# Kernel tuning notes

Hardware: AMD Instinct MI355X
Metric: run time of the kernel (lower is better)

## Reference

```python
"""Hybrid parallel-branch decoder trunk (Griffin-style gated merge of four causal token mixers).

Inputs:
  x          (BATCH, SEQ, D_MODEL) float32 residual stream
  norm_g     (DEPTH, D_MODEL)               pre-mixer RMSNorm gains
  w_in       (DEPTH, D_MODEL, IN_COLS)      single combined input projection (all branches + merge gates)
  pool_w     (DEPTH, N_GROUPS, GROUP_W, GROUP_W)  per-group linear map of the pooling mixer
  pool_scale (DEPTH, BRANCH_W)              per-channel scale of the pooling mixer
  conv_w     (DEPTH, CONV_K, BRANCH_W)      depthwise conv (width 31) of the Conformer module
  conv_b     (DEPTH, BRANCH_W)
  conv_ln_g, conv_ln_b (DEPTH, BRANCH_W)    channel LayerNorm after the depthwise conv
  sgu_ln_g, sgu_ln_b   (DEPTH, BRANCH_W)    LayerNorm on the gMLP v half
  sgu_w      (DEPTH, N_GROUPS, CHUNK, CHUNK) per-group causal position-mixing matrices
  sgu_b      (DEPTH, N_GROUPS, CHUNK)       per-position bias of the spatial gating unit
  sc_w       (DEPTH, SHORT_K, BRANCH_W)     depthwise width-3 short conv
  w_branch   (DEPTH, N_BRANCH, BRANCH_W, D_MODEL) per-branch projection to D_MODEL
  w_o        (DEPTH, D_MODEL, D_MODEL)      single output projection after the gated merge
  final_g    (D_MODEL,)                     final RMSNorm gain
Output: (BATCH, SEQ, D_MODEL)
"""
import jax, jax.numpy as jnp
from jax import lax

D_MODEL = 1024
BATCH = 32
SEQ = 2048
DEPTH = 2

N_BRANCH = 4
BRANCH_W = D_MODEL // 2
N_GROUPS = 4
GROUP_W = BRANCH_W // N_GROUPS
POOL_WINDOWS = (2, 4, 8, 16)
CONV_K = 31
SHORT_K = 3
CHUNK = 128
N_PIECES = 12
N_BRANCH_COLS = N_PIECES * BRANCH_W
IN_COLS = N_BRANCH_COLS + N_BRANCH * D_MODEL
RMS_EPS = 1e-6
LN_EPS = 1e-5


def rms_norm(x, g):
    xf = x.astype(jnp.float32)
    y = xf * lax.rsqrt(jnp.mean(xf * xf, axis=-1, keepdims=True) + RMS_EPS)
    return (y * g.astype(jnp.float32)).astype(x.dtype)


def layer_norm(x, g, b):
    xf = x.astype(jnp.float32)
    mu = jnp.mean(xf, axis=-1, keepdims=True)
    var = jnp.mean(jnp.square(xf - mu), axis=-1, keepdims=True)
    y = (xf - mu) * lax.rsqrt(var + LN_EPS)
    return (y * g.astype(jnp.float32) + b.astype(jnp.float32)).astype(x.dtype)


def causal_dwconv(x, w):
    k, c = w.shape
    return lax.conv_general_dilated(
        x, w[:, None, :].astype(x.dtype), window_strides=(1,), padding=[(k - 1, 0)],
        dimension_numbers=("NWC", "WIO", "NWC"), feature_group_count=c)


def pool_mixer(xa, pool_w, pool_scale):
    b, s, _ = xa.shape
    xf = xa.astype(jnp.float32)
    csum = jnp.cumsum(xf, axis=1)
    t = jnp.arange(1, s + 1, dtype=jnp.float32)
    groups = []
    for j, win in enumerate(POOL_WINDOWS):
        cj = csum[..., j * GROUP_W:(j + 1) * GROUP_W]
        prev = jnp.pad(cj, ((0, 0), (win, 0), (0, 0)))[:, :s]
        mean = (cj - prev) / jnp.minimum(t, float(win))[None, :, None]
        groups.append(mean - xf[..., j * GROUP_W:(j + 1) * GROUP_W])
    pooled = jnp.stack(groups, axis=2)
    mixed = jnp.einsum("bsgc,gcd->bsgd", pooled, pool_w.astype(jnp.float32))
    return (mixed.reshape(b, s, BRANCH_W) * pool_scale.astype(jnp.float32)).astype(xa.dtype)


def conformer_conv(a, gb, conv_w, conv_b, ln_g, ln_b):
    y = a * jax.nn.sigmoid(gb)
    y = causal_dwconv(y, conv_w) + conv_b.astype(y.dtype)
    return jax.nn.silu(layer_norm(y, ln_g, ln_b))


def spatial_gating(u, v, ln_g, ln_b, sgu_w, sgu_b):
    b, s, _ = u.shape
    v = layer_norm(v, ln_g, ln_b).reshape(b, s // CHUNK, CHUNK, N_GROUPS, GROUP_W)
    mask = jnp.tril(jnp.ones((CHUNK, CHUNK), dtype=v.dtype))
    ws = sgu_w.astype(v.dtype) * mask[None]
    sp = jnp.einsum("gts,bnsgc->bntgc", ws, v) + sgu_b.T.astype(v.dtype)[None, None, :, :, None]
    return u * sp.reshape(b, s, BRANCH_W)


def short_gated_conv(bg, cg, xs, sc_w):
    return bg * causal_dwconv(cg * xs, sc_w)


def setup_inputs(seed: int = 0) -> dict:
    key = jax.random.key(seed)
    ks = jax.random.split(key, 20)
    f32 = jnp.float32
    nrm = lambda k, shape, scale: jax.random.normal(k, shape, f32) * scale
    return {
        "x": jax.random.normal(ks[0], (BATCH, SEQ, D_MODEL), f32),
        "norm_g": 1.0 + nrm(ks[1], (DEPTH, D_MODEL), 0.02),
        "w_in": nrm(ks[2], (DEPTH, D_MODEL, IN_COLS), D_MODEL ** -0.5),
        "pool_w": nrm(ks[3], (DEPTH, N_GROUPS, GROUP_W, GROUP_W), GROUP_W ** -0.5),
        "pool_scale": 1.0 + nrm(ks[4], (DEPTH, BRANCH_W), 0.02),
        "conv_w": nrm(ks[5], (DEPTH, CONV_K, BRANCH_W), CONV_K ** -0.5),
        "conv_b": nrm(ks[6], (DEPTH, BRANCH_W), 0.01),
        "conv_ln_g": 1.0 + nrm(ks[7], (DEPTH, BRANCH_W), 0.02),
        "conv_ln_b": nrm(ks[8], (DEPTH, BRANCH_W), 0.01),
        "sgu_ln_g": 1.0 + nrm(ks[9], (DEPTH, BRANCH_W), 0.02),
        "sgu_ln_b": nrm(ks[10], (DEPTH, BRANCH_W), 0.01),
        "sgu_w": nrm(ks[11], (DEPTH, N_GROUPS, CHUNK, CHUNK), CHUNK ** -0.5),
        "sgu_b": 1.0 + nrm(ks[12], (DEPTH, N_GROUPS, CHUNK), 0.01),
        "sc_w": nrm(ks[13], (DEPTH, SHORT_K, BRANCH_W), SHORT_K ** -0.5),
        "w_branch": nrm(ks[14], (DEPTH, N_BRANCH, BRANCH_W, D_MODEL), BRANCH_W ** -0.5),
        "w_o": nrm(ks[15], (DEPTH, D_MODEL, D_MODEL), D_MODEL ** -0.5),
        "final_g": 1.0 + nrm(ks[16], (D_MODEL,), 0.02),
    }


def reference(x, norm_g, w_in, pool_w, pool_scale, conv_w, conv_b, conv_ln_g, conv_ln_b,
              sgu_ln_g, sgu_ln_b, sgu_w, sgu_b, sc_w, w_branch, w_o, final_g):
    b, s, d = x.shape
    for l in range(DEPTH):
        h = rms_norm(x, norm_g[l])
        proj = jnp.einsum("bsd,dk->bsk", h, w_in[l].astype(h.dtype))
        (p_x, p_gate, c_a, c_b, c_gate, g_u, g_v, g_gate,
         s_b, s_c, s_x, s_gate) = jnp.split(proj[..., :N_BRANCH_COLS], N_PIECES, axis=-1)
        merge_gates = jax.nn.sigmoid(proj[..., N_BRANCH_COLS:].reshape(b, s, N_BRANCH, d))

        z_pool = pool_mixer(p_x, pool_w[l], pool_scale[l]) * jax.nn.silu(p_gate)
        z_conv = conformer_conv(c_a, c_b, conv_w[l], conv_b[l], conv_ln_g[l], conv_ln_b[l]) * jax.nn.silu(c_gate)
        z_sgu = spatial_gating(g_u, g_v, sgu_ln_g[l], sgu_ln_b[l], sgu_w[l], sgu_b[l]) * jax.nn.silu(g_gate)
        z_sc = short_gated_conv(s_b, s_c, s_x, sc_w[l]) * jax.nn.silu(s_gate)

        z = jnp.stack([z_pool, z_conv, z_sgu, z_sc], axis=2)
        branch_out = jnp.einsum("bsnc,ncd->bsnd", z, w_branch[l].astype(z.dtype))
        merged = jnp.sum(merge_gates * branch_out, axis=2)
        x = x + jnp.einsum("bsd,de->bse", merged, w_o[l].astype(merged.dtype))
    return rms_norm(x, final_g)
```

## Files before the change

### kernel.hip

```cpp
#include <hip/hip_runtime.h>
#include <hip/hip_cooperative_groups.h>
#include <cstdio>
namespace cg = cooperative_groups;

#ifndef MULTI_LAUNCH
#define MULTI_LAUNCH 0
#endif

#ifndef REP_N
#define REP_N 1
#endif
#ifndef REP_A
#define REP_A 1
#endif
#ifndef REP_B
#define REP_B 1
#endif
#ifndef REP_C
#define REP_C 1
#endif
#define REP_M0 1
#define REP_M1 1
#define REP_M2 1
#define REP_M3 1
#define LAS __attribute__((address_space(3)))
typedef unsigned short bf16_t;
typedef short bf16x8 __attribute__((ext_vector_type(8)));
typedef float f32x4 __attribute__((ext_vector_type(4)));
typedef float f32x2 __attribute__((ext_vector_type(2)));
typedef unsigned u32x4 __attribute__((ext_vector_type(4)));
typedef unsigned u32x2 __attribute__((ext_vector_type(2)));

constexpr int DM = 1024, SEQ = 2048, NTOK = 32 * 2048, DEPTH = 2, BWID = 512, INC = 10240, GATE0 = 6144;
constexpr int PP = 6144;
constexpr int NS = 2, TS = NTOK / NS;
constexpr int LDS_BYTES = 139264;
constexpr int VP = 1040;

struct Params {
    const float* in[17];
    float* out;
    unsigned char* ws;
    int ts, ns, ph_lo, ph_hi;
    unsigned long long o_win, o_wb, o_wo, o_pw, o_sw, o_h, o_z, o_bar, o_proj;
};

__device__ __forceinline__ int otid() { int t = threadIdx.x; asm volatile("" : "+v"(t)); return t; }
__device__ __forceinline__ unsigned cvt_pk_bf16(float lo, float hi) { unsigned r; asm volatile("v_cvt_pk_bf16_f32 %0, %1, %2" : "=v"(r) : "v"(lo), "v"(hi)); return r; }
__device__ __forceinline__ bf16_t f2bf(float f) { unsigned u = __float_as_uint(f); u += 0x7FFFu + ((u >> 16) & 1u); return (bf16_t)(u >> 16); }
__device__ __forceinline__ void unpack8(const u32x4 v, float (&f)[8]) {
    f[0] = __uint_as_float(v.x << 16); f[1] = __uint_as_float(v.x & 0xffff0000u); f[2] = __uint_as_float(v.y << 16); f[3] = __uint_as_float(v.y & 0xffff0000u);
    f[4] = __uint_as_float(v.z << 16); f[5] = __uint_as_float(v.z & 0xffff0000u); f[6] = __uint_as_float(v.w << 16); f[7] = __uint_as_float(v.w & 0xffff0000u);
}
__device__ __forceinline__ u32x4 pack8(const float (&f)[8]) { u32x4 r; r.x = cvt_pk_bf16(f[0], f[1]); r.y = cvt_pk_bf16(f[2], f[3]); r.z = cvt_pk_bf16(f[4], f[5]); r.w = cvt_pk_bf16(f[6], f[7]); return r; }
__device__ __forceinline__ void unpack4(const u32x2 v, float (&f)[4]) { f[0] = __uint_as_float(v.x << 16); f[1] = __uint_as_float(v.x & 0xffff0000u); f[2] = __uint_as_float(v.y << 16); f[3] = __uint_as_float(v.y & 0xffff0000u); }
__device__ __forceinline__ float sigm(float x) { return __builtin_amdgcn_rcpf(1.0f + __expf(-x)); }
__device__ __forceinline__ float silu(float x) { return x * sigm(x); }
__device__ __forceinline__ void load8f(const float* p, float (&f)[8]) { const f32x4 a = *(const f32x4*)p, b = *(const f32x4*)(p + 4); f[0] = a[0]; f[1] = a[1]; f[2] = a[2]; f[3] = a[3]; f[4] = b[0]; f[5] = b[1]; f[6] = b[2]; f[7] = b[3]; }
__device__ __forceinline__ float wave_sum(float v) {
#pragma unroll
    for (int o = 32; o >= 1; o >>= 1) v += __shfl_xor(v, o);
    return v;
}
__device__ __forceinline__ u32x2 tr_read(unsigned lds_addr) { u32x2 r; asm volatile("ds_read_b64_tr_b16 %0, %1\n\ts_waitcnt lgkmcnt(0)" : "=&v"(r) : "v"(lds_addr) : "memory"); return r; }

namespace pg8 {
constexpr int BM = 256, BK = 64, HALF = 128, HTB = HALF * BK * 2, STAGE_BYTES = 8 * HTB, NXCD = 8, WGM = 8;
__device__ __forceinline__ int lds_byte(int r, int c) { const int st = (r >> 4) * 2 + (c >> 5), rr = r & 15, cc = c & 31, ob = rr * 64 + cc * 2; return st * 1024 + (ob ^ (((ob >> 9) & 1) << 5)); }
__device__ __forceinline__ void stage_rc(int b, int& R, int& C) { const int st = b / 1024, sb = b % 1024, swz = sb ^ (((sb >> 9) & 1) << 5); R = (st >> 1) * 16 + swz / 64; C = (st & 1) * 32 + (swz % 64) / 2; }
__device__ __forceinline__ int perm32(int rho) { const int n = rho >> 4, i = rho & 15; return 8 * (i >> 2) + 4 * n + (i & 3); }

struct Unit { int pm, pn, br; };
struct Gemm { const bf16_t* A; const bf16_t* Bt; };

template <int NM, int NN, int NBR>
struct Order {
    int G, c;
    __device__ __forceinline__ bool next(int i, Unit& u) const {
        constexpr int nwg = NM * NN;
        const int ti = i / NBR;
        const long L = (long)ti * G + c; if (L >= nwg) return false;
        int wgid = (int)L; { constexpr int q = nwg / NXCD, r = nwg % NXCD; const int xcd = wgid % NXCD, off = wgid / NXCD; wgid = (xcd < r ? xcd * (q + 1) : r * (q + 1) + (xcd - r) * q) + off; }
        constexpr int nig = WGM * NN; const int gid = wgid / nig, fm = gid * WGM, gsz = (NM - fm) < WGM ? (NM - fm) : WGM;
        u.pm = fm + ((wgid % nig) % gsz); u.pn = (wgid % nig) / gsz; u.br = i % NBR; return true;
    }
    __device__ __forceinline__ void brow(const Unit& u, int& r0, int& r1) const { r0 = u.pn * BM; r1 = r0 + HALF; }
};
struct OrderA : Order<TS / 256, INC / 256, 1> {
    __device__ __forceinline__ void brow(const Unit& u, int& r0, int& r1) const {
        const int pn = u.pn;
        if (pn < 8) { const int pc = pn >> 1; const int piece = (pc == 0) ? 0 : (pc == 1) ? 1 : (pc == 2) ? 4 : 6; r0 = piece * 512 + (pn & 1) * 256; r1 = r0 + HALF; }
        else if (pn < 24) { const int q = (pn - 8) >> 2, sub = (pn - 8) & 3; const int pa = (q == 0) ? 2 : (q == 1) ? 9 : (q == 2) ? 8 : 5, pb = (q == 0) ? 3 : (q == 1) ? 10 : (q == 2) ? 11 : 7;
            r0 = pa * 512 + HALF * sub; r1 = pb * 512 + HALF * sub; }
        else { r0 = pn * BM; r1 = r0 + HALF; }
    }
};

struct EpiProj {
    static constexpr bool PERM = true;
    static __device__ __forceinline__ bool zero_after(const Unit&) { return true; }
    bf16_t* O; bf16_t* G;
    __device__ __forceinline__ void operator()(f32x4 (&acc)[2][2][4][2], const Unit& u, int wr, int wc, int fr_, int fq) const {
        int fr = fr_; asm volatile("" : "+v"(fr));
        if (u.pn < 8) {
            const int pc = u.pn >> 1; const int slot = (pc == 0) ? 0 : (pc == 1) ? 1 : (pc == 2) ? 3 : 5;
            const int row0 = u.pm * BM + wr * 64 + fr, col0 = (u.pn & 1) * BM + wc * 32 + 8 * fq;
            bf16_t* Op = O + (size_t)slot * TS * BWID;
#pragma unroll
            for (int ai = 0; ai < 2; ++ai)
#pragma unroll
                for (int m = 0; m < 4; ++m) { bf16_t* rowp = Op + (size_t)(row0 + ai * HALF + m * 16) * BWID + col0;
#pragma unroll
                    for (int bj = 0; bj < 2; ++bj) { const f32x4 v0 = acc[ai][bj][m][0], v1 = acc[ai][bj][m][1];
                        u32x4 w; w.x = cvt_pk_bf16(v0[0], v0[1]); w.y = cvt_pk_bf16(v0[2], v0[3]); w.z = cvt_pk_bf16(v1[0], v1[1]); w.w = cvt_pk_bf16(v1[2], v1[3]);
                        __builtin_nontemporal_store(w, (u32x4*)(rowp + bj * HALF)); } }
        } else if (u.pn < GATE0 / BM) {
            const int q = (u.pn - 8) >> 2, sub = (u.pn - 8) & 3; const int slot = (q == 0) ? 2 : (q == 1) ? 7 : (q == 2) ? 6 : 4;
            const int row0 = u.pm * BM + wr * 64 + fr, col0 = sub * HALF + wc * 32 + 8 * fq;
            bf16_t* Op = O + (size_t)slot * TS * BWID;
// ... 56 lines not shown
                        fd[0] = (float)(d & 0xffu); fd[1] = (float)((d >> 8) & 0xffu); fd[2] = (float)((d >> 16) & 0xffu); fd[3] = (float)(d >> 24);
#pragma unroll
                        for (int j = 0; j < 4; ++j) acc[ai][bj][m][n][j] *= fc[j] * (lastb ? (1.0f / 255.0f) : __builtin_amdgcn_rcpf(fd[j]));
                    }
                    if (lastb) { const f32x4 v0 = acc[ai][bj][m][0], v1 = acc[ai][bj][m][1];
                        u32x4 w; w.x = cvt_pk_bf16(v0[0], v0[1]); w.y = cvt_pk_bf16(v0[2], v0[3]); w.z = cvt_pk_bf16(v1[0], v1[1]); w.w = cvt_pk_bf16(v1[2], v1[3]);
                        *(u32x4*)(merged + ((size_t)u.pm * BM + lrow0 + ai * HALF + m * 16) * DM + u.pn * BM + lcol0 + bj * HALF) = w; }
                }
    }
};
struct EpiRes {
    static constexpr bool PERM = false;
    static __device__ __forceinline__ bool zero_after(const Unit&) { return true; }
    const float* res; float* C; int ldc;
    __device__ __forceinline__ void operator()(const f32x4 (&acc)[2][2][4][2], const Unit& u, int wr, int wc, int fr_, int fq) const {
        int fr = fr_; asm volatile("" : "+v"(fr));
        const int row0 = u.pm * BM + wr * 64 + fr, col0 = u.pn * BM + wc * 32 + 4 * fq;
#pragma unroll
        for (int ai = 0; ai < 2; ++ai)
#pragma unroll
            for (int m = 0; m < 4; ++m) { const size_t off = (size_t)(row0 + ai * HALF + m * 16) * ldc + col0;
                f32x4 rv[2][2];
#pragma unroll
                for (int bj = 0; bj < 2; ++bj)
#pragma unroll
                    for (int n = 0; n < 2; ++n) rv[bj][n] = *(const f32x4*)(res + off + bj * HALF + n * 16);
#pragma unroll
                for (int bj = 0; bj < 2; ++bj)
#pragma unroll
                    for (int n = 0; n < 2; ++n) *(f32x4*)(C + off + bj * HALF + n * 16) = acc[ai][bj][m][n] + rv[bj][n]; }
    }
};

template <int K, size_t A_BR, size_t B_BR, class Epi, class Sched>
__device__ __forceinline__ void gemm_phase(LAS unsigned char* lds, const Gemm g, const Sched& S, const Epi& E) {
    const int tid = otid(), wid = __builtin_amdgcn_readfirstlane(tid >> 6), lane = tid & 63, wr = wid >> 2, wc = wid & 3, fr = lane & 15, fq = lane >> 4;
    constexpr int nt = K / BK;
    unsigned voffA[2], voffB[2];
#pragma unroll
    for (int i = 0; i < 2; ++i) { int R, C; stage_rc(tid * 16 + i * 8192, R, C); const int Rb = Epi::PERM ? ((R & ~31) + perm32(R & 31)) : R;
        voffA[i] = (unsigned)(R * K + C) * 2u; voffB[i] = (unsigned)(Rb * K + C) * 2u; }
    constexpr size_t kstep = (size_t)(BK * 2);
    constexpr size_t hstep = (size_t)HALF * K * 2;
    constexpr size_t tstep = 2 * hstep;
    const unsigned ldsw = (unsigned)wid * 1024u;
    const int aoff = lds_byte(wr * 64 + fr, fq * 8), boff = lds_byte(wc * 32 + fr, fq * 8);
#define PG8_SA(b, h) (((b) * 2 + (h)) * HTB)
#define PG8_SB(b, h) ((4 + (b) * 2 + (h)) * HTB)
#define PG8_STAGE(bufoff, gbase, voff) do { _Pragma("unroll") for (int _i = 0; _i < 2; ++_i) \
        __builtin_amdgcn_global_load_lds((const unsigned*)((const char*)(gbase) + (voff)[_i]), (LAS unsigned*)(lds + (bufoff) + ldsw + _i * 8192), 16, 0, 0); } while (0)
#define PG8_LDA(dst, b, h) do { _Pragma("unroll") for (int m = 0; m < 4; ++m) _Pragma("unroll") for (int k = 0; k < 2; ++k) dst[m][k] = *(const LAS bf16x8*)(lds + PG8_SA(b, h) + aoff + m * 2048 + k * 1024); } while (0)
#define PG8_LDB(dst, b, h) do { _Pragma("unroll") for (int n = 0; n < 2; ++n) _Pragma("unroll") for (int k = 0; k < 2; ++k) dst[n][k] = *(const LAS bf16x8*)(lds + PG8_SB(b, h) + boff + n * 2048 + k * 1024); } while (0)
#define PG8_MMA(ai, bj, At, Bt) do { __builtin_amdgcn_s_setprio(1); _Pragma("unroll") for (int m = 0; m < 4; ++m) _Pragma("unroll") for (int n = 0; n < 2; ++n) _Pragma("unroll") for (int k = 0; k < 2; ++k) \
        acc[ai][bj][m][n] = __builtin_amdgcn_mfma_f32_16x16x32_bf16(Bt[n][k], At[m][k], acc[ai][bj][m][n], 0, 0, 0); __builtin_amdgcn_s_setprio(0); } while (0)
#define PG8_WAIT_V(n) asm volatile("s_waitcnt vmcnt(" #n ")" ::: "memory")
#define PG8_WAIT_L(n) asm volatile("s_waitcnt lgkmcnt(" #n ")" ::: "memory")
#define PG8_BAR __builtin_amdgcn_s_barrier()
#define PG8_SCHED __builtin_amdgcn_sched_barrier(0)
    Unit cur, nxt; int ui = 0;
    if (!S.next(0, cur)) return;
    f32x4 acc[2][2][4][2];
#pragma unroll
    for (int a = 0; a < 2; ++a)
#pragma unroll
        for (int b = 0; b < 2; ++b)
#pragma unroll
            for (int m = 0; m < 4; ++m)
#pragma unroll
                for (int n = 0; n < 2; ++n) acc[a][b][m][n] = (f32x4){0.f, 0.f, 0.f, 0.f};
    bf16x8 At[4][2], B0[2][2], B1[2][2];
    const char* cA = (const char*)g.A + (size_t)cur.pm * tstep + (size_t)cur.br * A_BR; int rb0, rb1; S.brow(cur, rb0, rb1);
    const char* cB = (const char*)g.Bt + (size_t)rb0 * (K * 2) + (size_t)cur.br * B_BR; const char* cBh = (const char*)g.Bt + (size_t)rb1 * (K * 2) + (size_t)cur.br * B_BR;
    PG8_STAGE(PG8_SB(0, 0), cB, voffB); PG8_STAGE(PG8_SA(0, 0), cA, voffA); PG8_STAGE(PG8_SB(0, 1), cBh, voffB); PG8_STAGE(PG8_SA(0, 1), cA + hstep, voffA);
    if (wr == 1) PG8_BAR;
    PG8_WAIT_V(4); PG8_BAR;
    PG8_STAGE(PG8_SB(1, 0), cB + kstep, voffB); PG8_STAGE(PG8_SA(1, 0), cA + kstep, voffA); PG8_STAGE(PG8_SB(1, 1), cBh + kstep, voffB);
    PG8_WAIT_V(6); PG8_BAR;
    for (;;) {
        const bool has_next = S.next(ui + 1, nxt);
        const char* nA = has_next ? (const char*)g.A + (size_t)nxt.pm * tstep + (size_t)nxt.br * A_BR : cA; int rn0 = 0, rn1 = 0; if (has_next) S.brow(nxt, rn0, rn1);
        const char* nB = has_next ? (const char*)g.Bt + (size_t)rn0 * (K * 2) + (size_t)nxt.br * B_BR : cB; const char* nBh = has_next ? (const char*)g.Bt + (size_t)rn1 * (K * 2) + (size_t)nxt.br * B_BR : cBh;
        for (int t = 0; t < nt; t += 2) {
            const bool last = (t == nt - 2);
            const char* a1 = cA + (size_t)(t + 1) * kstep;
            const char* a2 = last ? nA : cA + (size_t)(t + 2) * kstep; const char* b2 = last ? nB : cB + (size_t)(t + 2) * kstep; const char* b2h = last ? nBh : cBh + (size_t)(t + 2) * kstep;
            const char* a3 = a2 + kstep; const char* b3 = b2 + kstep; const char* b3h = b2h + kstep;
            PG8_LDB(B0, 0, 0); PG8_SCHED; PG8_LDA(At, 0, 0); PG8_STAGE(PG8_SA(1, 1), a1 + hstep, voffA);
            PG8_WAIT_L(8); PG8_BAR; PG8_WAIT_L(0); PG8_MMA(0, 0, At, B0); PG8_BAR; PG8_SCHED;
            PG8_LDB(B1, 0, 1); PG8_STAGE(PG8_SB(0, 0), b2, voffB);
            PG8_BAR; PG8_WAIT_L(0); PG8_MMA(0, 1, At, B1); PG8_BAR;
            PG8_LDA(At, 0, 1); PG8_STAGE(PG8_SA(0, 0), a2, voffA);
            PG8_BAR; PG8_WAIT_L(0); PG8_MMA(1, 0, At, B0); PG8_BAR; PG8_SCHED;
            PG8_STAGE(PG8_SB(0, 1), b2h, voffB);
            PG8_WAIT_V(6); PG8_BAR; PG8_MMA(1, 1, At, B1); PG8_BAR;
            PG8_LDB(B0, 1, 0); PG8_SCHED; PG8_LDA(At, 1, 0); PG8_STAGE(PG8_SA(0, 1), a2 + hstep, voffA);
            PG8_WAIT_L(8); PG8_BAR; PG8_WAIT_L(0); PG8_MMA(0, 0, At, B0); PG8_BAR; PG8_SCHED;
            PG8_LDB(B1, 1, 1); PG8_STAGE(PG8_SB(1, 0), b3, voffB);
            PG8_BAR; PG8_WAIT_L(0); PG8_MMA(0, 1, At, B1); PG8_BAR;
            PG8_LDA(At, 1, 1); PG8_STAGE(PG8_SA(1, 0), a3, voffA);
            PG8_BAR; PG8_WAIT_L(0); PG8_MMA(1, 0, At, B0); PG8_BAR; PG8_SCHED;
            PG8_STAGE(PG8_SB(1, 1), b3h, voffB);
            PG8_WAIT_V(6); PG8_BAR; PG8_MMA(1, 1, At, B1); PG8_BAR;
        }
        E(acc, cur, wr, wc, fr, fq);
        if (!has_next) break;
        if (Epi::zero_after(cur))
#pragma unroll
        for (int a = 0; a < 2; ++a)
#pragma unroll
            for (int b = 0; b < 2; ++b)
#pragma unroll
                for (int m = 0; m < 4; ++m)
#pragma unroll
// ... 70 lines not shown
        ss = wave_sum(ss);
        const float r = rsqrtf(ss * (1.0f / 1024.0f) + 1e-6f);
#pragma unroll
        for (int i = 0; i < 2; ++i) { float o[8];
#pragma unroll
            for (int j = 0; j < 8; ++j) o[j] = v[i][j] * r * gv[i][j];
            *(u32x4*)(h + (size_t)row * DM + 512 * i + 8 * lane) = pack8(o); }
    }
}
__device__ void phase_norm_final(float* __restrict__ x, const float* __restrict__ g, int rows) {
    const int tid = otid(), lane = tid & 63, w = tid >> 6;
    float gv[2][8];
    load8f(g + 8 * lane, gv[0]); load8f(g + 512 + 8 * lane, gv[1]);
    for (int row = blockIdx.x * 8 + w; row < rows; row += gridDim.x * 8) {
        float* xr = x + (size_t)row * DM + 8 * lane;
        float v[2][8]; load8f(xr, v[0]); load8f(xr + 512, v[1]);
        float ss = 0.f;
#pragma unroll
        for (int i = 0; i < 2; ++i)
#pragma unroll
            for (int j = 0; j < 8; ++j) ss += v[i][j] * v[i][j];
        ss = wave_sum(ss);
        const float r = rsqrtf(ss * (1.0f / 1024.0f) + 1e-6f);
#pragma unroll
        for (int i = 0; i < 2; ++i) {
            f32x4 a, b;
#pragma unroll
            for (int j = 0; j < 4; ++j) { a[j] = v[i][j] * r * gv[i][j]; b[j] = v[i][4 + j] * r * gv[i][4 + j]; }
            *(f32x4*)(xr + 512 * i) = a; *(f32x4*)(xr + 512 * i + 4) = b; }
    }
}

#define PO(k) ((size_t)(k) * TS * BWID)
__device__ void mix_sc(const Params& p, int l, const bf16_t* __restrict__ proj, bf16_t* __restrict__ z3, int r0, int pos0) {
    const int tid = otid(), lane = tid & 63, w = tid >> 6, c0 = lane * 8;
    const float* scw = p.in[13] + (size_t)l * 3 * BWID + c0;
    float w0[8], w1[8], w2[8]; load8f(scw, w0); load8f(scw + BWID, w1); load8f(scw + 2 * BWID, w2);
    const int r = r0 + 16 * w, pos = pos0 + 16 * w;
    const bf16_t* bgp = proj + PO(6) + c0; const bf16_t* cxp = proj + PO(7) + c0;
    u32x4 vb[16], vc[18];
    vc[0] = (u32x4){0u, 0u, 0u, 0u}; vc[1] = vc[0];
    if (pos > 0) { vc[0] = *(const u32x4*)(cxp + (size_t)(r - 2) * BWID); vc[1] = *(const u32x4*)(cxp + (size_t)(r - 1) * BWID); }
#pragma unroll
    for (int jj = 0; jj < 16; ++jj) { vb[jj] = *(const u32x4*)(bgp + (size_t)(r + jj) * BWID); vc[2 + jj] = *(const u32x4*)(cxp + (size_t)(r + jj) * BWID); }
    float p2[8], p1[8];
    unpack8(vc[0], p2); unpack8(vc[1], p1);
#pragma unroll
    for (int jj = 0; jj < 16; ++jj) {
        float b[8], cur[8], o[8]; unpack8(vb[jj], b); unpack8(vc[2 + jj], cur);
#pragma unroll
        for (int j = 0; j < 8; ++j) { o[j] = b[j] * (w0[j] * p2[j] + w1[j] * p1[j] + w2[j] * cur[j]); p2[j] = p1[j]; p1[j] = cur[j]; }
        *(u32x4*)(z3 + (size_t)(r + jj) * BWID + c0) = pack8(o);
    }
}

__device__ void mix_conv(const Params& p, int l, const bf16_t* __restrict__ proj, bf16_t* __restrict__ z1, int r0, int pos0, LAS unsigned char* lds) {
    const int tid = otid(), lane = tid & 63, w = tid >> 6, c0 = lane * 8;
    LAS unsigned char* Y = lds; LAS unsigned char* W = lds + 94 * VP;
    const float* cw = p.in[5] + (size_t)l * 31 * BWID;
    for (int i = tid; i < 31 * 64; i += 512) { const int k = i >> 6, cgp = i & 63; float f[8]; load8f(cw + k * BWID + cgp * 8, f); *(LAS u32x4*)(W + k * 1024 + cgp * 16) = pack8(f); }
    float bias[8], lng[8], lnb[8];
    load8f(p.in[6] + (size_t)l * BWID + c0, bias); load8f(p.in[7] + (size_t)l * BWID + c0, lng); load8f(p.in[8] + (size_t)l * BWID + c0, lnb);
    for (int q = 0; q < 2; ++q) {
        const int tr = r0 + 64 * q, tp = pos0 + 64 * q;
        __syncthreads();
        {
            u32x4 la[12];
#pragma unroll
            for (int i = 0; i < 12; ++i) { const int row = 12 * w + i; const bool valid = (row < 94) && (tp - 30 + row >= 0);
                la[i] = (u32x4){0u, 0u, 0u, 0u};
                if (valid) la[i] = *(const u32x4*)(proj + (size_t)(tr - 30 + row) * BWID + PO(2) + c0); }
#pragma unroll
            for (int i = 0; i < 12; ++i) { const int row = 12 * w + i; if (row < 94) *(LAS u32x4*)(Y + row * VP + lane * 16) = la[i]; }
        }
        __syncthreads();
        u32x4 gtv[8];
#pragma unroll
        for (int j = 0; j < 8; ++j) gtv[j] = *(const u32x4*)(proj + (size_t)(tr + 8 * w + j) * BWID + PO(3) + c0);
        float acc[8][8];
#pragma unroll
        for (int j = 0; j < 8; ++j)
#pragma unroll
            for (int c = 0; c < 8; ++c) acc[j][c] = bias[c];
#pragma unroll 1
        for (int k = 0; k < 31; ++k) {
            float wv[8]; unpack8(*(const LAS u32x4*)(W + k * 1024 + lane * 16), wv);
#pragma unroll
            for (int j = 0; j < 8; ++j) { float yv[8]; unpack8(*(const LAS u32x4*)(Y + (8 * w + j + k) * VP + lane * 16), yv);
#pragma unroll
                for (int c = 0; c < 8; ++c) acc[j][c] += wv[c] * yv[c]; }
        }
#pragma unroll
        for (int j = 0; j < 8; ++j) {
            float s = 0.f, ss = 0.f;
#pragma unroll
            for (int c = 0; c < 8; ++c) { s += acc[j][c]; ss += acc[j][c] * acc[j][c]; }
            s = wave_sum(s); ss = wave_sum(ss);
            const float mean = s * (1.0f / 512.0f); const float var = fmaxf(ss * (1.0f / 512.0f) - mean * mean, 0.f); const float rstd = rsqrtf(var + 1e-5f);
            const int row = tr + 8 * w + j;
            float gt[8], o[8]; unpack8(gtv[j], gt);
#pragma unroll
            for (int c = 0; c < 8; ++c) { const float v = (acc[j][c] - mean) * rstd * lng[c] + lnb[c]; o[c] = silu(v) * silu(gt[c]); }
            *(u32x4*)(z1 + (size_t)row * BWID + c0) = pack8(o);
        }
    }
}

__device__ __forceinline__ u32x4 sel4(bool c, const u32x4 a, const u32x4 b) { u32x4 r; r.x = c ? a.x : b.x; r.y = c ? a.y : b.y; r.z = c ? a.z : b.z; r.w = c ? a.w : b.w; return r; }

__device__ void mix_pool(const Params& p, int l, const bf16_t* __restrict__ proj, bf16_t* __restrict__ z0, int r0, int pos0, LAS unsigned char* lds) {
    const int tid = otid(), lane = tid & 63, w = tid >> 6, c0 = lane * 8;
    LAS unsigned char* P = lds;
    {
        const int g4 = lane >> 4, win = 2 << g4;
        const int r = r0 + 16 * w, pos = pos0 + 16 * w;
        u32x4 R[32];
#pragma unroll
        for (int i = 0; i < 16; ++i) { R[i] = (u32x4){0u, 0u, 0u, 0u}; if (pos > 0) R[i] = *(const u32x4*)(proj + (size_t)(r - 16 + i) * BWID + c0); }
#pragma unroll
        for (int i = 0; i < 16; ++i) R[16 + i] = *(const u32x4*)(proj + (size_t)(r + i) * BWID + c0);
        float S[8];
#pragma unroll
        for (int j = 0; j < 8; ++j) S[j] = 0.f;
#pragma unroll
        for (int i = 1; i <= 16; ++i) { float x[8]; unpack8(R[16 - i], x); const float mk = (i <= win) ? 1.0f : 0.0f;
#pragma unroll
            for (int j = 0; j < 8; ++j) S[j] += mk * x[j]; }
#pragma unroll
        for (int jj = 0; jj < 16; ++jj) {
            const int ps = pos + jj; float xv[8], xo[8], o[8];
            unpack8(R[16 + jj], xv);
            const u32x4 ro = sel4(g4 < 2, sel4(g4 == 0, R[16 + jj - 2], R[16 + jj - 4]), sel4(g4 == 2, R[16 + jj - 8], R[jj]));
            unpack8(ro, xo);
            const int cnt = (ps + 1 < win) ? ps + 1 : win; const float inv = 1.0f / (float)cnt;
#pragma unroll
            for (int j = 0; j < 8; ++j) { S[j] += xv[j] - xo[j]; o[j] = S[j] * inv - xv[j]; }
            *(LAS u32x4*)(P + (16 * w + jj) * VP + lane * 16) = pack8(o);
        }
    }
    __syncthreads();
    {
        const int g = w >> 1, fr = lane & 15, fq = lane >> 4;
        const bf16_t* pwT = (const bf16_t*)(p.ws + p.o_pw) + (size_t)(l * 4 + g) * 128 * 128;
// ... 1 lines not shown
#pragma unroll
        for (int tt = 0; tt < 8; ++tt)
#pragma unroll
            for (int dt = 0; dt < 4; ++dt) gtv[tt][dt] = *(const u32x2*)(proj + (size_t)(r0 + 16 * tt + fr) * BWID + PO(1) + 64 * w + 16 * dt + 4 * fq);
        bf16x8 A[4][4];
#pragma unroll
        for (int dt = 0; dt < 4; ++dt)
#pragma unroll
            for (int kk = 0; kk < 4; ++kk) A[dt][kk] = *(const bf16x8*)(pwT + (size_t)(64 * (w & 1) + 16 * dt + fr) * 128 + 32 * kk + 8 * fq);
        const float* psc = p.in[4] + (size_t)l * BWID;
        f32x4 sc[4];
#pragma unroll
        for (int dt = 0; dt < 4; ++dt) sc[dt] = *(const f32x4*)(psc + 64 * w + 16 * dt + 4 * fq);
#pragma unroll
        for (int tt = 0; tt < 8; ++tt) {
            bf16x8 Bf[4];
#pragma unroll
            for (int kk = 0; kk < 4; ++kk) Bf[kk] = *(const LAS bf16x8*)(P + (16 * tt + fr) * VP + (128 * g + 32 * kk + 8 * fq) * 2);
            f32x4 acc[4];
#pragma unroll
            for (int dt = 0; dt < 4; ++dt) { acc[dt] = (f32x4){0.f, 0.f, 0.f, 0.f};
#pragma unroll
                for (int kk = 0; kk < 4; ++kk) acc[dt] = __builtin_amdgcn_mfma_f32_16x16x32_bf16(A[dt][kk], Bf[kk], acc[dt], 0, 0, 0); }
            const int row = r0 + 16 * tt + fr;
#pragma unroll
            for (int dt = 0; dt < 4; ++dt) { const int d = 64 * w + 16 * dt + 4 * fq;
                float gt[4]; unpack4(gtv[tt][dt], gt);
                u32x2 o; o.x = cvt_pk_bf16(acc[dt][0] * sc[dt][0] * silu(gt[0]), acc[dt][1] * sc[dt][1] * silu(gt[1])); o.y = cvt_pk_bf16(acc[dt][2] * sc[dt][2] * silu(gt[2]), acc[dt][3] * sc[dt][3] * silu(gt[3]));
                *(u32x2*)(z0 + (size_t)row * BWID + d) = o; }
        }
    }
}

__device__ void mix_sgu(const Params& p, int l, const bf16_t* __restrict__ proj, bf16_t* __restrict__ z2, int r0, LAS unsigned char* lds) {
    const int tid = otid(), lane = tid & 63, w = tid >> 6, c0 = lane * 8;
    LAS unsigned char* V = lds;
    {
        float lng[8], lnb[8]; load8f(p.in[9] + (size_t)l * BWID + c0, lng); load8f(p.in[10] + (size_t)l * BWID + c0, lnb);
        u32x4 R[16];
#pragma unroll
        for (int jj = 0; jj < 16; ++jj) R[jj] = *(const u32x4*)(proj + (size_t)(r0 + 16 * w + jj) * BWID + PO(5) + c0);
#pragma unroll
        for (int jj = 0; jj < 16; ++jj) {
            float x[8], o[8]; unpack8(R[jj], x);
            float s = 0.f, ss = 0.f;
#pragma unroll
            for (int c = 0; c < 8; ++c) { s += x[c]; ss += x[c] * x[c]; }
            s = wave_sum(s); ss = wave_sum(ss);
            const float mean = s * (1.0f / 512.0f); const float var = fmaxf(ss * (1.0f / 512.0f) - mean * mean, 0.f); const float rstd = rsqrtf(var + 1e-5f);
#pragma unroll
            for (int c = 0; c < 8; ++c) o[c] = (x[c] - mean) * rstd * lng[c] + lnb[c];
            *(LAS u32x4*)(V + (16 * w + jj) * VP + lane * 16) = pack8(o);
        }
    }
    __syncthreads();
    {
        const int g = w >> 1, fr = lane & 15, fq = lane >> 4;
        const unsigned vbase = (unsigned)(size_t)V;
        bf16x8 A[4][4];
#pragma unroll
        for (int ct = 0; ct < 4; ++ct)
#pragma unroll
            for (int kk = 0; kk < 4; ++kk) {
                const unsigned a = vbase + (unsigned)((32 * kk + 8 * fq + (fr >> 2)) * VP + (64 * w + 16 * ct + 4 * (fr & 3)) * 2);
                const u32x2 lo = tr_read(a), hi = tr_read(a + 4 * VP);
                u32x4 t; t.x = lo.x; t.y = lo.y; t.z = hi.x; t.w = hi.y;
                A[ct][kk] = __builtin_bit_cast(bf16x8, t);
// ... 2 lines not shown
        const float* sb = p.in[12] + (size_t)(l * 4 + g) * 128;
#pragma unroll
        for (int hb = 0; hb < 2; ++hb) {
            u32x2 uu[4][4]; bf16x8 Wf[4][4]; float bias[4];
#pragma unroll
            for (int t4 = 0; t4 < 4; ++t4) { const int tt = hb * 4 + t4; const bf16_t* pr = proj + (size_t)(r0 + 16 * tt + fr) * BWID + 64 * w + 4 * fq;
#pragma unroll
                for (int ct = 0; ct < 4; ++ct) uu[t4][ct] = *(const u32x2*)(pr + PO(4) + 16 * ct);
#pragma unroll
                for (int kk = 0; kk < 4; ++kk) if (kk < (tt >> 1) + 1) Wf[t4][kk] = *(const bf16x8*)(swm + (size_t)(16 * tt + fr) * 128 + 32 * kk + 8 * fq);
                bias[t4] = sb[16 * tt + fr]; }
#pragma unroll
            for (int t4 = 0; t4 < 4; ++t4) { const int tt = hb * 4 + t4;
                f32x4 acc[4];
#pragma unroll
                for (int ct = 0; ct < 4; ++ct) acc[ct] = (f32x4){0.f, 0.f, 0.f, 0.f};
#pragma unroll
                for (int kk = 0; kk < 4; ++kk) if (kk < (tt >> 1) + 1) {
#pragma unroll
                    for (int ct = 0; ct < 4; ++ct) acc[ct] = __builtin_amdgcn_mfma_f32_16x16x32_bf16(A[ct][kk], Wf[t4][kk], acc[ct], 0, 0, 0); }
                const int row = r0 + 16 * tt + fr;
#pragma unroll
                for (int ct = 0; ct < 4; ++ct) { const int c = 64 * w + 16 * ct + 4 * fq;
                    float u[4]; unpack4(uu[t4][ct], u);
                    u32x2 o; o.x = cvt_pk_bf16(u[0] * (acc[ct][0] + bias[t4]), u[1] * (acc[ct][1] + bias[t4])); o.y = cvt_pk_bf16(u[2] * (acc[ct][2] + bias[t4]), u[3] * (acc[ct][3] + bias[t4]));
                    *(u32x2*)(z2 + (size_t)row * BWID + c) = o; }
            }
        }
    }
}

__device__ void phase_mix(const Params& p, int l, const bf16_t* proj, bf16_t* z, LAS unsigned char* lds) {
    constexpr int nchunk = TS / 128;
    constexpr size_t zs = (size_t)TS * BWID;
    for (int i = blockIdx.x; i < 4 * nchunk; i += gridDim.x) {
        const int br = i / nchunk, j = i % nchunk, r0 = j * 128, pos0 = (j & 15) * 128;
        if (br == 0) for (int rr = 0; rr < REP_M0; ++rr) { mix_pool(p, l, proj, z, r0, pos0, lds); __syncthreads(); }
        else if (br == 1) for (int rr = 0; rr < REP_M1; ++rr) { mix_conv(p, l, proj, z + zs, r0, pos0, lds); __syncthreads(); }
        else if (br == 2) for (int rr = 0; rr < REP_M2; ++rr) { mix_sgu(p, l, proj, z + 2 * zs, r0, lds); __syncthreads(); }
        else for (int rr = 0; rr < REP_M3; ++rr) { mix_sc(p, l, proj, z + 3 * zs, r0, pos0); __syncthreads(); }
    }
}

#define XB_TMO      128
#define XB_XCNT(j)  (256  + 64 * (j))
#define XB_XSUB(j)  (1280 + 64 * (j))
#define XB_XGEN(j)  (2304 + 64 * (j))
#define XB_TOP      3328
#define XB_TOPGEN   3392
#define XCD_BAR_WORDS 3456
#define XB_SPIN_CAP (1u << 20)
__device__ __forceinline__ unsigned xb_ld(unsigned* p)              { return __hip_atomic_load(p, __ATOMIC_RELAXED, __HIP_MEMORY_SCOPE_AGENT); }
__device__ __forceinline__ unsigned xb_add(unsigned* p, unsigned v) { return __hip_atomic_fetch_add(p, v, __ATOMIC_RELAXED, __HIP_MEMORY_SCOPE_AGENT); }
__device__ __forceinline__ unsigned xb_xcc_id() { return (unsigned)__builtin_amdgcn_s_getreg((3 << 11) | 20) & 0xFu; }
#define XB_SPIN(cond, bar) do { unsigned _sp = 0; while (cond) { __builtin_amdgcn_s_sleep(1); \
    if ((++_sp & 255u) == 0u) { if (xb_ld(&(bar)[XB_TMO])) break; if (_sp > XB_SPIN_CAP) { atomicAdd(&(bar)[XB_TMO], 1u); break; } } } } while (0)
struct XcdBarrier { unsigned* bar; unsigned x; volatile LAS unsigned* st; };
__device__ __forceinline__ XcdBarrier xcd_barrier_post(unsigned* bar, volatile LAS unsigned* st) {
    XcdBarrier b; b.bar = bar; b.x = xb_xcc_id(); b.st = st;
    if (threadIdx.x == 0) (void)xb_add(&bar[XB_XCNT(b.x)], 1u);
    return b;
}
__device__ __forceinline__ void xcd_barrier_complete(unsigned* bar, unsigned x, unsigned& nloc, unsigned& nx) {
    const unsigned G = gridDim.x * gridDim.y * gridDim.z;
    unsigned sum, cnt, mine, sp = 0u;
    for (;;) {
        sum = 0u; cnt = 0u; mine = 0u;
#pragma unroll
        for (unsigned j = 0; j < 16; ++j) { const unsigned c = xb_ld(&bar[XB_XCNT(j)]); sum += c; cnt += (c > 0u) ? 1u : 0u; mine = (j == x) ? c : mine; }
        if (sum == G) break;
        __builtin_amdgcn_s_sleep(1);
        if ((++sp & 255u) == 0u) { if (xb_ld(&bar[XB_TMO])) break; if (sp > XB_SPIN_CAP) { atomicAdd(&bar[XB_TMO], 1u); break; } }
    }
// ... 14 lines not shown
            asm volatile("s_waitcnt vmcnt(0)" ::: "memory");
            const unsigned og = xb_add(&bar[XB_TOP], 1u);
            const unsigned tg = og / nx;
            if (og + 1u == (tg + 1u) * nx) xb_add(&bar[XB_TOPGEN], 1u);
            else XB_SPIN(xb_ld(&bar[XB_TOPGEN]) == tg, bar);
            __builtin_amdgcn_fence(__ATOMIC_ACQUIRE, "agent");
            xb_add(&bar[XB_XGEN(b.x)], 1u);
            asm volatile("s_waitcnt vmcnt(0)" ::: "memory");
        } else {
            XB_SPIN(xb_ld(&bar[XB_XGEN(b.x)]) == gen, bar);
            __builtin_amdgcn_fence(__ATOMIC_ACQUIRE, "agent");
            asm volatile("s_waitcnt vmcnt(0)" ::: "memory");
        }
    }
    __syncthreads();
}

__global__ void __launch_bounds__(512) mk_forward(Params p) {
    extern __shared__ __attribute__((aligned(16))) unsigned char lds_raw[];
    LAS unsigned char* lds = (LAS unsigned char*)lds_raw;
    cg::grid_group grid = cg::this_grid();
    volatile LAS unsigned* stw = (volatile LAS unsigned*)(lds + LDS_BYTES - 16);
    if (threadIdx.x == 0) { stw[0] = 0u; stw[1] = 0u; }
    __syncthreads();
    const XcdBarrier xbar = xcd_barrier_post((unsigned*)(p.ws + p.o_bar), stw);
    int ph = 0;
#define PHASE_ON (ph >= p.ph_lo && ph < p.ph_hi)
#ifndef XSYNC
#define XSYNC 0
#endif
#define PHASE_END do { if (PHASE_ON && ph + 1 < p.ph_hi) { if (ph == 0) grid.sync(); else xcd_barrier(xbar); for (int xs = 0; xs < XSYNC; ++xs) xcd_barrier(xbar); } ++ph; } while (0)
    constexpr int ts = TS;
    bf16_t* win = (bf16_t*)(p.ws + p.o_win); bf16_t* wb = (bf16_t*)(p.ws + p.o_wb); bf16_t* wo = (bf16_t*)(p.ws + p.o_wo);
    bf16_t* h0 = (bf16_t*)(p.ws + p.o_h); bf16_t* z = (bf16_t*)(p.ws + p.o_z); bf16_t* proj = (bf16_t*)(p.ws + p.o_proj);

    if (PHASE_ON) phase_prep(p, lds);
    PHASE_END;
#pragma unroll 1
    for (int l = 0; l < DEPTH; ++l) {
        const float* xin = (l == 0) ? p.in[0] : p.out;
#pragma unroll 1
        for (int s = 0; s < NS; ++s) {
            const size_t tok0 = (size_t)s * ts;
            bf16_t* h = h0 + tok0 * DM; bf16_t* merged = h;
            if (l > 0) { if (PHASE_ON) phase_norm_bf16(xin + tok0 * DM, p.in[1] + (size_t)l * DM, h, ts);
                PHASE_END; }
            if (PHASE_ON) for (int rep = 0; rep < REP_A; ++rep) { pg8::Gemm g{h, win + (size_t)l * DM * INC}; pg8::OrderA S; S.G = (int)gridDim.x; S.c = (int)blockIdx.x; pg8::EpiProj E{proj, proj + (size_t)8 * TS * BWID}; pg8::gemm_phase<DM, 0, 0>(lds, g, S, E); }
            PHASE_END;
            if (PHASE_ON) for (int rep = 0; rep < REP_B; ++rep) phase_mix(p, l, proj, z, lds);
            PHASE_END;
            if (PHASE_ON) for (int rep = 0; rep < REP_C; ++rep) { pg8::Gemm g{z, wb + (size_t)l * 4 * BWID * DM}; pg8::Order<TS / 256, DM / 256, 4> S{(int)gridDim.x, (int)blockIdx.x};
                pg8::EpiGate E{proj + (size_t)8 * TS * BWID, merged}; pg8::gemm_phase<BWID, (size_t)TS * BWID * 2, (size_t)BWID * DM * 2>(lds, g, S, E); }
            PHASE_END;
            if (PHASE_ON) { pg8::Gemm g{merged, wo + (size_t)l * DM * DM}; pg8::Order<TS / 256, DM / 256, 1> S{(int)gridDim.x, (int)blockIdx.x};
                pg8::EpiRes E{xin + tok0 * DM, p.out + tok0 * DM, DM}; pg8::gemm_phase<DM, 0, 0>(lds, g, S, E); }
            PHASE_END;
        }
    }
    if (PHASE_ON) phase_norm_final(p.out, p.in[16], NTOK);
    PHASE_END;
}

extern "C" void kernel_launch(void* const* d_in, const int* in_sizes, int n_in, void* d_out, int out_size, void* d_ws, size_t ws_size, hipStream_t stream) {
    static int grid = 0;
    if (grid == 0) {
        int dev = 0, cus = 0, per_cu = 0;
        hipGetDevice(&dev); hipDeviceGetAttribute(&cus, hipDeviceAttributeMultiprocessorCount, dev);
        if (hipFuncSetAttribute((const void*)mk_forward, hipFuncAttributeMaxDynamicSharedMemorySize, LDS_BYTES) != hipSuccess) { fprintf(stderr, "hipFuncSetAttribute failed\n"); grid = -1; return; }
        if (hipOccupancyMaxActiveBlocksPerMultiprocessor(&per_cu, (const void*)mk_forward, 512, LDS_BYTES) != hipSuccess || per_cu < 1) { fprintf(stderr, "occupancy query: %d\n", per_cu); per_cu = 1; }
        (void)hipGetLastError();
        grid = cus * per_cu;
    }
    if (grid < 0) return;
    Params p{};
    for (int i = 0; i < 17; ++i) p.in[i] = (const float*)d_in[i];
    p.out = (float*)d_out; p.ws = (unsigned char*)d_ws;
    p.ns = NS; p.ts = TS;
    size_t o = 0;
    p.o_win = o; o += (size_t)DEPTH * DM * INC * 2;
    p.o_wb = o; o += (size_t)DEPTH * 4 * BWID * DM * 2;
    p.o_wo = o; o += (size_t)DEPTH * DM * DM * 2;
    p.o_pw = o; o += (size_t)DEPTH * 4 * 128 * 128 * 2;
    p.o_sw = o; o += (size_t)DEPTH * 4 * 128 * 128 * 2;
    p.o_bar = o; o += 16384;
    p.o_h = o; o += (size_t)NTOK * DM * 2;
    p.o_z = o; o += 4 * (size_t)p.ts * BWID * 2;
    p.o_proj = o; o += (size_t)p.ts * (8 * BWID * 2 + 4096);
    if (o > ws_size) { fprintf(stderr, "kernel_launch: workspace too small: need %zu, have %zu\n", o, ws_size); return; }
    const int nph = 1 + NS * 4 + (DEPTH - 1) * NS * 5 + 1;
    if (hipMemsetAsync((char*)d_ws + p.o_bar, 0, 16384, stream) != hipSuccess) { fprintf(stderr, "kernel_launch: memset failed\n"); return; }
#if MULTI_LAUNCH
    for (int ph = 0; ph < nph; ++ph) { p.ph_lo = ph; p.ph_hi = ph + 1; hipLaunchKernelGGL(mk_forward, dim3(grid), dim3(512), LDS_BYTES, stream, p); }
#else
    p.ph_lo = 0; p.ph_hi = nph;
    void* args[] = {&p};
    hipError_t e = hipLaunchCooperativeKernel((const void*)mk_forward, dim3(grid), dim3(512), args, LDS_BYTES, stream);
    if (e != hipSuccess) fprintf(stderr, "cooperative launch failed: %s (grid %d)\n", hipGetErrorString(e), grid);
#endif
}
```

Measured before the change: 4.701 ms.

## Process all tokens in one slab and write mixer outputs in place into proj

Drops the two-slab token split so each layer runs as one set of phases over all tokens, which halves the number of grid barriers. The separate z buffer is removed: mixer outputs are written into dead slots of the proj buffer, and the branch GEMM reads its A operand from those slots through a per-branch offset (OrderC::aoff). This shrinks the workspace footprint, but the larger working set per phase may reduce L2/MALL locality, and in-place reuse relies on those slots being dead once the mixers read them. The __restrict__ qualifiers are also removed from the mixer functions because proj and z now alias.

```diff
diff --git a/kernel.hip b/kernel.hip
--- a/kernel.hip
+++ b/kernel.hip
@@ -33,7 +33,7 @@
 
 constexpr int DM = 1024, SEQ = 2048, NTOK = 32 * 2048, DEPTH = 2, BWID = 512, INC = 10240, GATE0 = 6144;
 constexpr int PP = 6144;
-constexpr int NS = 2, TS = NTOK / NS;
+constexpr int NS = 1, TS = NTOK / NS;
 constexpr int LDS_BYTES = 139264;
 constexpr int VP = 1040;
 
@@ -85,6 +85,10 @@
         u.pm = fm + ((wgid % nig) % gsz); u.pn = (wgid % nig) / gsz; u.br = i % NBR; return true;
     }
     __device__ __forceinline__ void brow(const Unit& u, int& r0, int& r1) const { r0 = u.pn * BM; r1 = r0 + HALF; }
+    __device__ __forceinline__ size_t aoff(const Unit&) const { return 0; }
+};
+struct OrderC : Order<TS / 256, DM / 256, 4> {
+    __device__ __forceinline__ size_t aoff(const Unit& u) const { const int slot = (u.br == 0) ? 1 : (u.br == 1) ? 3 : (u.br == 2) ? 4 : 6; return (size_t)slot * TS * BWID * 2; }
 };
 struct OrderA : Order<TS / 256, INC / 256, 1> {
     __device__ __forceinline__ void brow(const Unit& u, int& r0, int& r1) const {
@@ -207,7 +211,7 @@
     }
 };
 
-template <int K, size_t A_BR, size_t B_BR, class Epi, class Sched>
+template <int K, size_t B_BR, class Epi, class Sched>
 __device__ __forceinline__ void gemm_phase(LAS unsigned char* lds, const Gemm g, const Sched& S, const Epi& E) {
     const int tid = otid(), wid = __builtin_amdgcn_readfirstlane(tid >> 6), lane = tid & 63, wr = wid >> 2, wc = wid & 3, fr = lane & 15, fq = lane >> 4;
     constexpr int nt = K / BK;
@@ -244,7 +248,7 @@
 #pragma unroll
                 for (int n = 0; n < 2; ++n) acc[a][b][m][n] = (f32x4){0.f, 0.f, 0.f, 0.f};
     bf16x8 At[4][2], B0[2][2], B1[2][2];
-    const char* cA = (const char*)g.A + (size_t)cur.pm * tstep + (size_t)cur.br * A_BR; int rb0, rb1; S.brow(cur, rb0, rb1);
+    const char* cA = (const char*)g.A + (size_t)cur.pm * tstep + S.aoff(cur); int rb0, rb1; S.brow(cur, rb0, rb1);
     const char* cB = (const char*)g.Bt + (size_t)rb0 * (K * 2) + (size_t)cur.br * B_BR; const char* cBh = (const char*)g.Bt + (size_t)rb1 * (K * 2) + (size_t)cur.br * B_BR;
     PG8_STAGE(PG8_SB(0, 0), cB, voffB); PG8_STAGE(PG8_SA(0, 0), cA, voffA); PG8_STAGE(PG8_SB(0, 1), cBh, voffB); PG8_STAGE(PG8_SA(0, 1), cA + hstep, voffA);
     if (wr == 1) PG8_BAR;
@@ -253,7 +257,7 @@
     PG8_WAIT_V(6); PG8_BAR;
     for (;;) {
         const bool has_next = S.next(ui + 1, nxt);
-        const char* nA = has_next ? (const char*)g.A + (size_t)nxt.pm * tstep + (size_t)nxt.br * A_BR : cA; int rn0 = 0, rn1 = 0; if (has_next) S.brow(nxt, rn0, rn1);
+        const char* nA = has_next ? (const char*)g.A + (size_t)nxt.pm * tstep + S.aoff(nxt) : cA; int rn0 = 0, rn1 = 0; if (has_next) S.brow(nxt, rn0, rn1);
         const char* nB = has_next ? (const char*)g.Bt + (size_t)rn0 * (K * 2) + (size_t)nxt.br * B_BR : cB; const char* nBh = has_next ? (const char*)g.Bt + (size_t)rn1 * (K * 2) + (size_t)nxt.br * B_BR : cBh;
         for (int t = 0; t < nt; t += 2) {
             const bool last = (t == nt - 2);
@@ -390,7 +394,7 @@
 }
 
 #define PO(k) ((size_t)(k) * TS * BWID)
-__device__ void mix_sc(const Params& p, int l, const bf16_t* __restrict__ proj, bf16_t* __restrict__ z3, int r0, int pos0) {
+__device__ void mix_sc(const Params& p, int l, const bf16_t* proj, bf16_t* z3, int r0, int pos0) {
     const int tid = otid(), lane = tid & 63, w = tid >> 6, c0 = lane * 8;
     const float* scw = p.in[13] + (size_t)l * 3 * BWID + c0;
     float w0[8], w1[8], w2[8]; load8f(scw, w0); load8f(scw + BWID, w1); load8f(scw + 2 * BWID, w2);
@@ -412,7 +416,7 @@
     }
 }
 
-__device__ void mix_conv(const Params& p, int l, const bf16_t* __restrict__ proj, bf16_t* __restrict__ z1, int r0, int pos0, LAS unsigned char* lds) {
+__device__ void mix_conv(const Params& p, int l, const bf16_t* proj, bf16_t* z1, int r0, int pos0, LAS unsigned char* lds) {
     const int tid = otid(), lane = tid & 63, w = tid >> 6, c0 = lane * 8;
     LAS unsigned char* Y = lds; LAS unsigned char* W = lds + 94 * VP;
     const float* cw = p.in[5] + (size_t)l * 31 * BWID;
@@ -466,7 +470,7 @@
 
 __device__ __forceinline__ u32x4 sel4(bool c, const u32x4 a, const u32x4 b) { u32x4 r; r.x = c ? a.x : b.x; r.y = c ? a.y : b.y; r.z = c ? a.z : b.z; r.w = c ? a.w : b.w; return r; }
 
-__device__ void mix_pool(const Params& p, int l, const bf16_t* __restrict__ proj, bf16_t* __restrict__ z0, int r0, int pos0, LAS unsigned char* lds) {
+__device__ void mix_pool(const Params& p, int l, const bf16_t* proj, bf16_t* z0, int r0, int pos0, LAS unsigned char* lds) {
     const int tid = otid(), lane = tid & 63, w = tid >> 6, c0 = lane * 8;
     LAS unsigned char* P = lds;
     {
@@ -534,7 +538,7 @@
     }
 }
 
-__device__ void mix_sgu(const Params& p, int l, const bf16_t* __restrict__ proj, bf16_t* __restrict__ z2, int r0, LAS unsigned char* lds) {
+__device__ void mix_sgu(const Params& p, int l, const bf16_t* proj, bf16_t* z2, int r0, LAS unsigned char* lds) {
     const int tid = otid(), lane = tid & 63, w = tid >> 6, c0 = lane * 8;
     LAS unsigned char* V = lds;
     {
@@ -603,13 +607,12 @@
 
 __device__ void phase_mix(const Params& p, int l, const bf16_t* proj, bf16_t* z, LAS unsigned char* lds) {
     constexpr int nchunk = TS / 128;
-    constexpr size_t zs = (size_t)TS * BWID;
     for (int i = blockIdx.x; i < 4 * nchunk; i += gridDim.x) {
         const int br = i / nchunk, j = i % nchunk, r0 = j * 128, pos0 = (j & 15) * 128;
-        if (br == 0) for (int rr = 0; rr < REP_M0; ++rr) { mix_pool(p, l, proj, z, r0, pos0, lds); __syncthreads(); }
-        else if (br == 1) for (int rr = 0; rr < REP_M1; ++rr) { mix_conv(p, l, proj, z + zs, r0, pos0, lds); __syncthreads(); }
-        else if (br == 2) for (int rr = 0; rr < REP_M2; ++rr) { mix_sgu(p, l, proj, z + 2 * zs, r0, lds); __syncthreads(); }
-        else for (int rr = 0; rr < REP_M3; ++rr) { mix_sc(p, l, proj, z + 3 * zs, r0, pos0); __syncthreads(); }
+        if (br == 0) for (int rr = 0; rr < REP_M0; ++rr) { mix_pool(p, l, proj, z + PO(1), r0, pos0, lds); __syncthreads(); }
+        else if (br == 1) for (int rr = 0; rr < REP_M1; ++rr) { mix_conv(p, l, proj, z + PO(3), r0, pos0, lds); __syncthreads(); }
+        else if (br == 2) for (int rr = 0; rr < REP_M2; ++rr) { mix_sgu(p, l, proj, z + PO(4), r0, lds); __syncthreads(); }
+        else for (int rr = 0; rr < REP_M3; ++rr) { mix_sc(p, l, proj, z + PO(6), r0, pos0); __syncthreads(); }
     }
 }
 
@@ -690,7 +693,7 @@
 #define PHASE_END do { if (PHASE_ON && ph + 1 < p.ph_hi) { if (ph == 0) grid.sync(); else xcd_barrier(xbar); for (int xs = 0; xs < XSYNC; ++xs) xcd_barrier(xbar); } ++ph; } while (0)
     constexpr int ts = TS;
     bf16_t* win = (bf16_t*)(p.ws + p.o_win); bf16_t* wb = (bf16_t*)(p.ws + p.o_wb); bf16_t* wo = (bf16_t*)(p.ws + p.o_wo);
-    bf16_t* h0 = (bf16_t*)(p.ws + p.o_h); bf16_t* z = (bf16_t*)(p.ws + p.o_z); bf16_t* proj = (bf16_t*)(p.ws + p.o_proj);
+    bf16_t* h0 = (bf16_t*)(p.ws + p.o_h); bf16_t* proj = (bf16_t*)(p.ws + p.o_proj);
 
     if (PHASE_ON) phase_prep(p, lds);
     PHASE_END;
@@ -703,15 +706,15 @@
             bf16_t* h = h0 + tok0 * DM; bf16_t* merged = h;
             if (l > 0) { if (PHASE_ON) phase_norm_bf16(xin + tok0 * DM, p.in[1] + (size_t)l * DM, h, ts);
                 PHASE_END; }
-            if (PHASE_ON) for (int rep = 0; rep < REP_A; ++rep) { pg8::Gemm g{h, win + (size_t)l * DM * INC}; pg8::OrderA S; S.G = (int)gridDim.x; S.c = (int)blockIdx.x; pg8::EpiProj E{proj, proj + (size_t)8 * TS * BWID}; pg8::gemm_phase<DM, 0, 0>(lds, g, S, E); }
+            if (PHASE_ON) for (int rep = 0; rep < REP_A; ++rep) { pg8::Gemm g{h, win + (size_t)l * DM * INC}; pg8::OrderA S; S.G = (int)gridDim.x; S.c = (int)blockIdx.x; pg8::EpiProj E{proj, proj + (size_t)8 * TS * BWID}; pg8::gemm_phase<DM, 0>(lds, g, S, E); }
             PHASE_END;
-            if (PHASE_ON) for (int rep = 0; rep < REP_B; ++rep) phase_mix(p, l, proj, z, lds);
+            if (PHASE_ON) phase_mix(p, l, proj, proj, lds);
             PHASE_END;
-            if (PHASE_ON) for (int rep = 0; rep < REP_C; ++rep) { pg8::Gemm g{z, wb + (size_t)l * 4 * BWID * DM}; pg8::Order<TS / 256, DM / 256, 4> S{(int)gridDim.x, (int)blockIdx.x};
-                pg8::EpiGate E{proj + (size_t)8 * TS * BWID, merged}; pg8::gemm_phase<BWID, (size_t)TS * BWID * 2, (size_t)BWID * DM * 2>(lds, g, S, E); }
+            if (PHASE_ON) for (int rep = 0; rep < REP_C; ++rep) { pg8::Gemm g{proj, wb + (size_t)l * 4 * BWID * DM}; pg8::OrderC S; S.G = (int)gridDim.x; S.c = (int)blockIdx.x;
+                pg8::EpiGate E{proj + (size_t)8 * TS * BWID, merged}; pg8::gemm_phase<BWID, (size_t)BWID * DM * 2>(lds, g, S, E); }
             PHASE_END;
             if (PHASE_ON) { pg8::Gemm g{merged, wo + (size_t)l * DM * DM}; pg8::Order<TS / 256, DM / 256, 1> S{(int)gridDim.x, (int)blockIdx.x};
-                pg8::EpiRes E{xin + tok0 * DM, p.out + tok0 * DM, DM}; pg8::gemm_phase<DM, 0, 0>(lds, g, S, E); }
+                pg8::EpiRes E{xin + tok0 * DM, p.out + tok0 * DM, DM}; pg8::gemm_phase<DM, 0>(lds, g, S, E); }
             PHASE_END;
         }
     }
@@ -742,7 +745,7 @@
     p.o_sw = o; o += (size_t)DEPTH * 4 * 128 * 128 * 2;
     p.o_bar = o; o += 16384;
     p.o_h = o; o += (size_t)NTOK * DM * 2;
-    p.o_z = o; o += 4 * (size_t)p.ts * BWID * 2;
+    p.o_z = 0;
     p.o_proj = o; o += (size_t)p.ts * (8 * BWID * 2 + 4096);
     if (o > ws_size) { fprintf(stderr, "kernel_launch: workspace too small: need %zu, have %zu\n", o, ws_size); return; }
     const int nph = 1 + NS * 4 + (DEPTH - 1) * NS * 5 + 1;
```

New measurement: 4.670 ms. Within noise of the previous version (-0.7%).
